# Optimization experiments

Measured on AMD Instinct MI355X. Metric: run time of the kernel, lower is better.

## Reference

```python
"""Hybrid autoregressive decoder trunk of DEPTH post-norm (DeepNorm) layers.

Every layer is a macaron sandwich:
  x <- LN(alpha*x + 0.5*SwiGLU_1(x))
  x <- LN(alpha*x + Mixer_l(x))
  x <- LN(alpha*x + 0.5*SwiGLU_2(x))
Even layers: Mixer = [Conformer convolution module || stick-breaking attention]
Odd layers:  Mixer = [RWKV-7 time mixing || multi-scale causal pooling]
Each mixer layer uses one combined input projection whose columns are split among
the head groups, and one output projection over the concatenated group outputs.
All mixing is causal (position t reads positions <= t; stick-breaking reads < t).

Input  x: (BATCH, SEQ, D_MODEL) float32
Output  : (BATCH, SEQ, D_MODEL)
"""
import jax, jax.numpy as jnp
from jax import lax

D_MODEL = 1024
BATCH = 4
SEQ = 8192
DEPTH = 2

N_EVEN = (DEPTH + 1) // 2
N_ODD = DEPTH // 2

DN_ALPHA = (2.0 * DEPTH) ** 0.25
DN_BETA = (8.0 * DEPTH) ** -0.25
LN_EPS = 1e-5

D_FF = 2816
FFN_RES = 0.5

CONV_DIM = D_MODEL // 2
CONV_WIDTH = 31
SB_HEADS = 8
SB_HEAD_DIM = 64
SB_DIM = SB_HEADS * SB_HEAD_DIM
Q_BLOCK = 128
IN0_DIM = 2 * CONV_DIM + 3 * SB_DIM
MIX0_DIM = CONV_DIM + SB_DIM

RW_HEADS = 8
RW_HEAD_DIM = 64
RW_DIM = RW_HEADS * RW_HEAD_DIM
DECAY_LORA = 64
ICLR_LORA = 64
GATE_LORA = 128
RW_IN_DIM = 3 * RW_DIM + DECAY_LORA + ICLR_LORA + GATE_LORA
RW_SPLITS = (RW_DIM, 2 * RW_DIM, 3 * RW_DIM, 3 * RW_DIM + DECAY_LORA, 3 * RW_DIM + DECAY_LORA + ICLR_LORA)
GN_EPS = RW_HEAD_DIM * 1e-5
POOL_WINDOWS = (2, 4, 8, 16)
POOL_GROUPS = 4
POOL_GROUP_DIM = 128
POOL_DIM = POOL_GROUPS * POOL_GROUP_DIM
IN1_DIM = RW_IN_DIM + POOL_DIM
MIX1_DIM = RW_DIM + POOL_DIM


def layer_norm(x, g, b, eps=LN_EPS):
    xf = x.astype(jnp.float32)
    mu = jnp.mean(xf, axis=-1, keepdims=True)
    var = jnp.mean(jnp.square(xf - mu), axis=-1, keepdims=True)
    y = (xf - mu) * lax.rsqrt(var + eps)
    return (y * g.astype(jnp.float32) + b.astype(jnp.float32)).astype(x.dtype)


def swiglu(x, w_in, w_out):
    gate, up = jnp.split(x @ w_in, 2, axis=-1)
    return (jax.nn.silu(gate) * up) @ w_out


def conformer_conv(u, w_dw, b_dw, g, b):
    a, gate = jnp.split(u, 2, axis=-1)
    h = a * jax.nn.sigmoid(gate)
    h = lax.conv_general_dilated(h, w_dw[:, None, :], window_strides=(1,),
                                 padding=[(CONV_WIDTH - 1, 0)],
                                 dimension_numbers=('NWC', 'WIO', 'NWC'),
                                 feature_group_count=CONV_DIM) + b_dw
    return jax.nn.silu(layer_norm(h, g, b))


def stick_breaking_attention(q, k, v):
    seq = q.shape[2]
    scale = SB_HEAD_DIM ** -0.5
    outs = []
    for blk in range(seq // Q_BLOCK):
        start = blk * Q_BLOCK
        end = start + Q_BLOCK
        z = jnp.einsum('bhqd,bhkd->bhqk', q[:, :, start:end], k[:, :, :end],
                       preferred_element_type=jnp.float32) * scale
        mask = jnp.arange(end)[None, :] < jnp.arange(start, end)[:, None]
        log_keep = jnp.where(mask, jax.nn.log_sigmoid(-z), 0.0)
        log_tail = lax.cumsum(log_keep, axis=3, reverse=True) - log_keep
        att = jnp.where(mask, jnp.exp(jax.nn.log_sigmoid(z) + log_tail), 0.0)
        outs.append(jnp.einsum('bhqk,bhkd->bhqd', att.astype(v.dtype), v[:, :, :end]))
    return jnp.concatenate(outs, axis=2)


def even_mixer(x, w_in, w_dw, b_dw, conv_g, conv_b, w_out):
    bsz, seq, _ = x.shape
    h = x @ w_in
    y_conv = conformer_conv(h[..., :2 * CONV_DIM], w_dw, b_dw, conv_g, conv_b)
    qkv = h[..., 2 * CONV_DIM:].reshape(bsz, seq, 3, SB_HEADS, SB_HEAD_DIM)
    qkv = jnp.transpose(qkv, (2, 0, 3, 1, 4))
    y_att = stick_breaking_attention(qkv[0], qkv[1], qkv[2])
    y_att = jnp.transpose(y_att, (0, 2, 1, 3)).reshape(bsz, seq, SB_DIM)
    return jnp.concatenate([y_conv, y_att], axis=-1) @ w_out


def token_shift(p, mu):
    p_prev = jnp.pad(p, ((0, 0), (1, 0), (0, 0)))[:, :-1]
    return p + (p_prev - p) * mu


def rwkv7_recurrence(r, w, k, v, a, b):
    bsz, seq, nh, nd = r.shape

    def step(state, inp):
        r_t, w_t, k_t, v_t, a_t, b_t = inp
        sa = jnp.einsum('bhij,bhj->bhi', state, a_t)
        state = (state * w_t[:, :, None, :] + sa[..., :, None] * b_t[..., None, :]
                 + v_t[..., :, None] * k_t[..., None, :])
        return state, jnp.einsum('bhij,bhj->bhi', state, r_t)

    xs = (jnp.moveaxis(r, 1, 0), jnp.moveaxis(w, 1, 0), jnp.moveaxis(k, 1, 0),
          jnp.moveaxis(v, 1, 0), jnp.moveaxis(a, 1, 0), jnp.moveaxis(b, 1, 0))
    state0 = jnp.zeros((bsz, nh, nd, nd), jnp.float32)
    _, y = lax.scan(step, state0, xs)
    return jnp.moveaxis(y, 0, 1)


def rwkv7_time_mix(p, mu, w0, w2, a0, a2, g2, k_k, k_a, r_k, lnx_g, lnx_b):
    bsz, seq, _ = p.shape
    f32 = jnp.float32
    p = token_shift(p, mu)
    r, k, v, w_lr, a_lr, g_lr = jnp.split(p, RW_SPLITS, axis=-1)
    log_w = -jax.nn.softplus(-(w0 + jnp.tanh(w_lr) @ w2).astype(f32)) - 0.5
    decay = jnp.exp(-jnp.exp(log_w))
    iclr = jax.nn.sigmoid((a0 + a_lr @ a2).astype(f32))
    gate = (jax.nn.sigmoid(g_lr) @ g2).astype(f32)

    def heads(t):
        return t.astype(f32).reshape(bsz, seq, RW_HEADS, RW_HEAD_DIM)

    r_h, k_h, v_h, w_h, a_h = heads(r), heads(k), heads(v), heads(decay), heads(iclr)
    kk = k_h * k_k.astype(f32)
    kk = kk * lax.rsqrt(jnp.maximum(jnp.sum(kk * kk, axis=-1, keepdims=True), 1e-24))
    k_h = k_h * (1.0 + (a_h - 1.0) * k_a.astype(f32))
    y = rwkv7_recurrence(r_h, w_h, k_h, v_h, -kk, kk * a_h)
    y = layer_norm(y, lnx_g, lnx_b, GN_EPS)
    y = y + jnp.sum(r_h * k_h * r_k.astype(f32), axis=-1, keepdims=True) * v_h
    return (y.reshape(bsz, seq, RW_DIM) * gate).astype(p.dtype)


def multiscale_pool(u, w_pool, b_pool, scale):
    bsz, seq, _ = u.shape
    ug = u.astype(jnp.float32).reshape(bsz, seq, POOL_GROUPS, POOL_GROUP_DIM)
    csum = jnp.pad(jnp.cumsum(ug, axis=1), ((0, 0), (1, 0), (0, 0), (0, 0)))
    t = jnp.arange(seq)
    outs = []
    for gi, win in enumerate(POOL_WINDOWS):
        c = csum[:, :, gi]
        lo = jnp.pad(c, ((0, 0), (win - 1, 0), (0, 0)))[:, :seq]
        count = jnp.minimum(t + 1, win).astype(jnp.float32)[None, :, None]
        outs.append((c[:, 1:] - lo) / count)
    pooled = (jnp.stack(outs, axis=2) - ug).astype(u.dtype)
    y = jnp.einsum('bsgc,gcd->bsgd', pooled, w_pool) + b_pool
    return y.reshape(bsz, seq, POOL_DIM) * scale


def odd_mixer(x, w_in, mu, w0, w2, a0, a2, g2, k_k, k_a, r_k, lnx_g, lnx_b,
              w_pool, b_pool, pool_scale, w_out):
    h = x @ w_in
    y_rw = rwkv7_time_mix(h[..., :RW_IN_DIM], mu, w0, w2, a0, a2, g2, k_k, k_a, r_k,
                          lnx_g, lnx_b)
    y_pool = multiscale_pool(h[..., RW_IN_DIM:], w_pool, b_pool, pool_scale)
    return jnp.concatenate([y_rw, y_pool], axis=-1) @ w_out


def setup_inputs(seed: int = 0) -> dict:
    key = jax.random.key(seed)
    ks = jax.random.split(key, 27)
    f32 = jnp.float32

    def nrm(k, shape, std):
        return std * jax.random.normal(k, shape, f32)

    return {
        "x": jax.random.normal(ks[0], (BATCH, SEQ, D_MODEL), f32),
        "ffn_in": nrm(ks[1], (DEPTH, 2, D_MODEL, 2 * D_FF), D_MODEL ** -0.5),
        "ffn_out": nrm(ks[2], (DEPTH, 2, D_FF, D_MODEL), DN_BETA * D_FF ** -0.5),
        "ln_g": 1.0 + nrm(ks[3], (DEPTH, 3, D_MODEL), 0.02),
        "ln_b": nrm(ks[4], (DEPTH, 3, D_MODEL), 0.02),
        "e_w_in": nrm(ks[5], (N_EVEN, D_MODEL, IN0_DIM), D_MODEL ** -0.5),
        "e_w_dw": nrm(ks[6], (N_EVEN, CONV_WIDTH, CONV_DIM), CONV_WIDTH ** -0.5),
        "e_b_dw": nrm(ks[7], (N_EVEN, CONV_DIM), 0.02),
        "e_conv_g": 1.0 + nrm(ks[8], (N_EVEN, CONV_DIM), 0.02),
        "e_conv_b": nrm(ks[9], (N_EVEN, CONV_DIM), 0.02),
        "e_w_out": nrm(ks[10], (N_EVEN, MIX0_DIM, D_MODEL), DN_BETA * MIX0_DIM ** -0.5),
        "o_w_in": nrm(ks[11], (N_ODD, D_MODEL, IN1_DIM), D_MODEL ** -0.5),
        "o_mu": jax.random.uniform(ks[12], (N_ODD, RW_IN_DIM), f32, 0.0, 1.0),
        "o_w0": jax.random.uniform(ks[13], (N_ODD, RW_DIM), f32, -6.0, -1.0),
        "o_w2": nrm(ks[14], (N_ODD, DECAY_LORA, RW_DIM), 0.1 * DECAY_LORA ** -0.5),
        "o_a0": nrm(ks[15], (N_ODD, RW_DIM), 0.1),
        "o_a2": nrm(ks[16], (N_ODD, ICLR_LORA, RW_DIM), 0.1 * ICLR_LORA ** -0.5),
        "o_g2": nrm(ks[17], (N_ODD, GATE_LORA, RW_DIM), GATE_LORA ** -0.5),
        "o_k_k": 0.85 + nrm(ks[18], (N_ODD, RW_HEADS, RW_HEAD_DIM), 0.02),
        "o_k_a": 1.0 + nrm(ks[19], (N_ODD, RW_HEADS, RW_HEAD_DIM), 0.02),
        "o_r_k": nrm(ks[20], (N_ODD, RW_HEADS, RW_HEAD_DIM), 0.1),
        "o_lnx_g": 1.0 + nrm(ks[21], (N_ODD, RW_HEADS, RW_HEAD_DIM), 0.02),
        "o_lnx_b": nrm(ks[22], (N_ODD, RW_HEADS, RW_HEAD_DIM), 0.02),
        "o_w_pool": nrm(ks[23], (N_ODD, POOL_GROUPS, POOL_GROUP_DIM, POOL_GROUP_DIM), POOL_GROUP_DIM ** -0.5),
        "o_b_pool": nrm(ks[24], (N_ODD, POOL_GROUPS, POOL_GROUP_DIM), 0.02),
        "o_pool_scale": 0.5 + nrm(ks[25], (N_ODD, POOL_DIM), 0.1),
        "o_w_out": nrm(ks[26], (N_ODD, MIX1_DIM, D_MODEL), DN_BETA * MIX1_DIM ** -0.5),
    }


def reference(x, ffn_in, ffn_out, ln_g, ln_b,
              e_w_in, e_w_dw, e_b_dw, e_conv_g, e_conv_b, e_w_out,
              o_w_in, o_mu, o_w0, o_w2, o_a0, o_a2, o_g2, o_k_k, o_k_a, o_r_k,
              o_lnx_g, o_lnx_b, o_w_pool, o_b_pool, o_pool_scale, o_w_out):
    for layer in range(DEPTH):
        f = swiglu(x, ffn_in[layer, 0], ffn_out[layer, 0])
        x = layer_norm(DN_ALPHA * x + FFN_RES * f, ln_g[layer, 0], ln_b[layer, 0])
        if layer % 2 == 0:
            i = layer // 2
            m = even_mixer(x, e_w_in[i], e_w_dw[i], e_b_dw[i], e_conv_g[i], e_conv_b[i], e_w_out[i])
        else:
            i = layer // 2
            m = odd_mixer(x, o_w_in[i], o_mu[i], o_w0[i], o_w2[i], o_a0[i], o_a2[i], o_g2[i],
                          o_k_k[i], o_k_a[i], o_r_k[i], o_lnx_g[i], o_lnx_b[i],
                          o_w_pool[i], o_b_pool[i], o_pool_scale[i], o_w_out[i])
        x = layer_norm(DN_ALPHA * x + m, ln_g[layer, 1], ln_b[layer, 1])
        f = swiglu(x, ffn_in[layer, 1], ffn_out[layer, 1])
        x = layer_norm(DN_ALPHA * x + FFN_RES * f, ln_g[layer, 2], ln_b[layer, 2])
    return x
```

## Files before the change

### kernel.hip

```cpp
#include <hip/hip_runtime.h>
#include <hip/hip_cooperative_groups.h>
#include <cstdio>
#include <cstdint>
namespace cg = cooperative_groups;
#ifndef MK_N_LAUNCHES
#define MK_N_LAUNCHES 1
#endif
namespace pg8 {
#define PG8_LAS __attribute__((address_space(3)))
typedef unsigned short bf16_t;
typedef short bf16x8 __attribute__((ext_vector_type(8)));
typedef float f32x4 __attribute__((ext_vector_type(4)));
typedef unsigned u32x4 __attribute__((ext_vector_type(4)));
constexpr int BM = 256, BK = 64, HALF = 128, HTB = HALF * BK * 2  , STAGE_BYTES = 8 * HTB, NXCD = 8, WGM = 8;

__host__ __device__ __forceinline__ int lds_byte(int r, int c) { const int st = (r >> 4) * 2 + (c >> 5), rr = r & 15, cc = c & 31, ob = rr * 64 + cc * 2; return st * 1024 + (ob ^ (((ob >> 9) & 1) << 5)); }
__host__ __device__ __forceinline__ void stage_rc(int b, int& R, int& C) { const int st = b / 1024, sb = b % 1024, swz = sb ^ (((sb >> 9) & 1) << 5); R = (st >> 1) * 16 + swz / 64; C = (st & 1) * 32 + (swz % 64) / 2; }
__host__ __device__ __forceinline__ int perm32(int rho) { const int n = rho >> 4, i = rho & 15; return 8 * (i >> 2) + 4 * n + (i & 3); }

struct Unit { int pm, pn; };
struct Gemm { const bf16_t* A; const bf16_t* Bt; int M, N, K; };

struct StaticOrder {
    int nM, nN, nwg, G, c;
// ... 168 lines not shown
            }
        }
        if constexpr (ALIGN_EPI) { if (wr == 0) PG8_BAR; }
        if constexpr (!Epi::AFTER_DRAIN) { E(acc, cur, wr, wc, fr, fq); S.done(cur); }
        if (!has_next) break;
#pragma unroll
        for (int a = 0; a < 2; ++a)
#pragma unroll
            for (int b = 0; b < 2; ++b)
#pragma unroll
                for (int m = 0; m < 4; ++m)
#pragma unroll
                    for (int n = 0; n < 2; ++n) acc[a][b][m][n] = (f32x4){0.f, 0.f, 0.f, 0.f};
        cur = nxt; cA = nA; cB = nB; ++ui;
        if constexpr (ALIGN_EPI) { if (wr == 1) PG8_BAR; }
    }
    PG8_WAIT_V(0);
    if constexpr (!ALIGN_EPI) { if (wr == 0) PG8_BAR; }
    PG8_BAR;
    if constexpr (Epi::AFTER_DRAIN) { E.fused(acc, cur, wr, wc, fr, fq, lds, wid, lane); S.done(cur); }
#undef PG8_SA
#undef PG8_SB
#undef PG8_STAGE
#undef PG8_LDA
#undef PG8_LDB
#undef PG8_MMA
#undef PG8_WAIT_V
#undef PG8_WAIT_L
#undef PG8_BAR
#undef PG8_SCHED
}
}
#define LAS __attribute__((address_space(3)))
typedef unsigned short bf16;
typedef float f32x4 __attribute__((ext_vector_type(4)));
typedef float f32x16 __attribute__((ext_vector_type(16)));
typedef short bf16x8 __attribute__((ext_vector_type(8)));
typedef unsigned v4u __attribute__((ext_vector_type(4)));
typedef unsigned v2u __attribute__((ext_vector_type(2)));
constexpr int NWAVES = 8, NTHR = 512;
constexpr int M = 32768, SEQ = 8192, D = 1024, DFF = 2816, NFF = 5632, IN0 = 2560, IN1 = 2304, RWD = 512;
constexpr float DN_ALPHA = 1.41421356237f, LN_EPS = 1e-5f, GN_EPS = 64e-5f;
constexpr size_t MiB = 1u << 20;
constexpr size_t WS_WFI = 1 * MiB, WFI_STRIDE = 11 * MiB;
constexpr size_t WS_WFO = 45 * MiB, WFO_STRIDE = 11 * MiB / 2;
constexpr size_t WS_EIN = 67 * MiB, WS_EOUT = 72 * MiB, WS_OIN = 74 * MiB, WS_OOUT = 78 * MiB + 512 * 1024;
constexpr size_t WS_XN = 90 * MiB;
constexpr size_t WS_H = 154 * MiB;
constexpr size_t WS_ARR = 298 * MiB;
constexpr size_t WS_MIX = 426 * MiB;
constexpr size_t WS_BON = 490 * MiB;
constexpr size_t WS_END = 492 * MiB;
constexpr int LDS_BYTES = 147456;
constexpr int NPH = 23;

__device__ __forceinline__ float bf2f(bf16 v) { return __uint_as_float((unsigned)v << 16); }
__device__ __forceinline__ unsigned f2bf(float f) { unsigned u = __float_as_uint(f); return (u + 0x7fffu + ((u >> 16) & 1u)) >> 16; }
__device__ __forceinline__ unsigned pk2(float lo, float hi) { return f2bf(lo) | (f2bf(hi) << 16); }
__device__ __forceinline__ float wave_sum(float v) {
#pragma unroll
    for (int o = 1; o < 64; o <<= 1) v += __shfl_xor(v, o);
    return v;
}
__device__ __forceinline__ float sigmoidf_(float x) { return 1.0f / (1.0f + __expf(-x)); }
__device__ __forceinline__ float softplusf_(float x) { return fmaxf(x, 0.f) + __logf(1.0f + __expf(-fabsf(x))); }

struct Args { const float* in[27]; float* out; unsigned char* ws; int ph_lo, ph_hi; };

__device__ __forceinline__ void transpose_item(const float* W, int K, int N, bf16* WT, int mode, LAS float* scr, int item, int lane) {
    const int nblk = N / 32, kb = item / nblk, nb = item % nblk, k0 = 64 * kb, n0 = 32 * nb;
    int d0 = n0;
    if (mode == 1) { if (n0 < DFF) d0 = (n0 >> 7) * 256 + (n0 & 127); else { const int n2 = n0 - DFF; d0 = (n2 >> 7) * 256 + 128 + (n2 & 127); } }
#pragma unroll 8
    for (int i = 0; i < 32; ++i) { const int kk = 2 * i + (lane >> 5); scr[kk * 33 + (lane & 31)] = W[(size_t)(k0 + kk) * N + n0 + (lane & 31)]; }
    asm volatile("s_waitcnt lgkmcnt(0)" ::: "memory");
    const int c = lane & 7;
#pragma unroll
    for (int j = 0; j < 4; ++j) { const int n = (lane >> 3) + 8 * j; const LAS float* s = scr + (8 * c) * 33 + n;
        v4u o; o.x = pk2(s[0 * 33], s[1 * 33]); o.y = pk2(s[2 * 33], s[3 * 33]); o.z = pk2(s[4 * 33], s[5 * 33]); o.w = pk2(s[6 * 33], s[7 * 33]);
        *(v4u*)(WT + (size_t)(d0 + n) * K + k0 + 8 * c) = o; }
    asm volatile("s_waitcnt lgkmcnt(0)" ::: "memory");
}

__device__ __forceinline__ void ln_phase(float* X, bf16* XN, const float* g, const float* b, bool write_xn, int gw, int NGW, int lane) {
    for (int m = gw; m < M; m += NGW) {
        f32x4* xr = (f32x4*)(X + (size_t)m * D) + lane;
        f32x4 v[4]; float s = 0.f;
#pragma unroll
        for (int j = 0; j < 4; ++j) { v[j] = xr[64 * j]; s += (v[j].x + v[j].y) + (v[j].z + v[j].w); }
        const float mean = wave_sum(s) * (1.f / D); float s2 = 0.f;
#pragma unroll
        for (int j = 0; j < 4; ++j) { v[j] = v[j] - mean; s2 += (v[j].x * v[j].x + v[j].y * v[j].y) + (v[j].z * v[j].z + v[j].w * v[j].w); }
        const float rstd = rsqrtf(wave_sum(s2) * (1.f / D) + LN_EPS);
        v2u* o8 = (v2u*)(XN + (size_t)m * D) + lane;
#pragma unroll
        for (int j = 0; j < 4; ++j) { const f32x4 gg = ((const f32x4*)g)[lane + 64 * j], bb = ((const f32x4*)b)[lane + 64 * j]; const f32x4 o = v[j] * rstd * gg + bb; xr[64 * j] = o;
            if (write_xn) { v2u w; w.x = pk2(o.x, o.y); w.y = pk2(o.z, o.w); o8[64 * j] = w; } }
    }
}

__device__ __forceinline__ void conv_unit(const bf16* P0, bf16* MIX, const float* wdw, const float* bdw, const float* cgam, const float* cbet, LAS float* lf, int unit, int tid, int wave, int lane) {
    const int t0g = unit * 32, tseq0 = t0g & (SEQ - 1);
    float h[62];
#pragma unroll
    for (int i = 0; i < 62; ++i) { float val = 0.f;
        if (tseq0 - 30 + i >= 0) { const size_t row = (size_t)(t0g - 30 + i); const float a = bf2f(P0[row * IN0 + tid]), g = bf2f(P0[row * IN0 + 512 + tid]); val = a * sigmoidf_(g); }
        h[i] = val; }
    float acc[32]; const float bias = bdw[tid];
#pragma unroll
    for (int tt = 0; tt < 32; ++tt) acc[tt] = bias;
#pragma unroll
    for (int j = 0; j < 31; ++j) { const float w = wdw[j * 512 + tid];
#pragma unroll
        for (int tt = 0; tt < 32; ++tt) acc[tt] = fmaf(w, h[tt + j], acc[tt]); }
#pragma unroll
    for (int tt = 0; tt < 32; ++tt) lf[tt * 512 + tid] = acc[tt];
    __syncthreads();
#pragma unroll 1
    for (int q = 0; q < 4; ++q) { const int tt = wave * 4 + q; float v[8]; float s = 0.f;
#pragma unroll
        for (int k = 0; k < 8; ++k) { v[k] = lf[tt * 512 + lane + 64 * k]; s += v[k]; }
        const float mean = wave_sum(s) * (1.f / 512.f); float s2 = 0.f;
#pragma unroll
        for (int k = 0; k < 8; ++k) { v[k] -= mean; s2 += v[k] * v[k]; }
        const float rstd = rsqrtf(wave_sum(s2) * (1.f / 512.f) + LN_EPS);
#pragma unroll
        for (int k = 0; k < 8; ++k) { const int c = lane + 64 * k; float y = v[k] * rstd * cgam[c] + cbet[c]; y = y * sigmoidf_(y); MIX[(size_t)(t0g + tt) * D + c] = (bf16)f2bf(y); } }
    __syncthreads();
}

__device__ __forceinline__ int crow(int reg, int h) { return (reg & 3) + 8 * (reg >> 2) + 4 * h; }
__device__ __forceinline__ void attn_unit(const bf16* P0, bf16* MIX, int u, int lane) {
    const int b = u >> 11, hd = (u >> 8) & 7, qb = u & 255;
    const int r = lane & 31, hh = lane >> 5;
    const size_t rowb = (size_t)b * SEQ;
    const bf16* Qp = P0 + (rowb + qb * 32 + r) * IN0 + 1024 + hd * 64 + 8 * hh;
    bf16x8 qf[4];
#pragma unroll
    for (int c = 0; c < 4; ++c) qf[c] = *(const bf16x8*)(Qp + 16 * c);
    f32x16 o0, o1;
#pragma unroll
    for (int i = 0; i < 16; ++i) { o0[i] = 0.f; o1[i] = 0.f; }
// ... 45 lines not shown
__device__ __forceinline__ void prep_unit(const bf16* P1, const OddW& W, bf16* Ar, bf16* Ae, bf16* Ak, bf16* Av, bf16* Akk, bf16* Ab, bf16* MIX, float* BON, LAS float* lf, int unit, int tid, int wave, int lane) {
    LAS float* lora = lf;
    LAS float* pooled = lf + 4096;
    const int t0g = unit * 16, tseq0 = t0g & (SEQ - 1);
#pragma unroll
    for (int k = 0; k < 8; ++k) { const int idx = tid + 512 * k, tok = idx >> 8, i = idx & 255; const size_t row = (size_t)(t0g + tok);
        const float cur = bf2f(P1[row * IN1 + 1536 + i]); const float prev = (tseq0 + tok > 0) ? bf2f(P1[(row - 1) * IN1 + 1536 + i]) : 0.f;
        const float x = cur + (prev - cur) * W.mu[1536 + i];
        lora[idx] = (i < 64) ? tanhf(x) : ((i < 128) ? x : sigmoidf_(x)); }
    const int grp = tid >> 7, win = 2 << grp;
    {
        float arr[31];
#pragma unroll
        for (int i = 0; i < 31; ++i) arr[i] = (tseq0 - 15 + i >= 0) ? bf2f(P1[(size_t)(t0g - 15 + i) * IN1 + 1792 + tid]) : 0.f;
#pragma unroll
        for (int tok = 0; tok < 16; ++tok) { float s = 0.f;
#pragma unroll
            for (int j = 0; j < 16; ++j) if (j < win) s += arr[15 + tok - j];
            const int cnt = min(tseq0 + tok + 1, win);
            pooled[tok * 512 + tid] = s / (float)cnt - arr[15 + tok]; }
    }
    __syncthreads();
    float aw[16], aa[16], ag[16], ap[16];
#pragma unroll
    for (int t = 0; t < 16; ++t) { aw[t] = 0.f; aa[t] = 0.f; ag[t] = 0.f; ap[t] = 0.f; }
#pragma unroll 1
    for (int i = 0; i < 64; i += 4) { float w[4], a[4];
#pragma unroll
        for (int e = 0; e < 4; ++e) { w[e] = W.w2[(i + e) * 512 + tid]; a[e] = W.a2[(i + e) * 512 + tid]; }
#pragma unroll
        for (int t = 0; t < 16; ++t) { const f32x4 lw = *(const LAS f32x4*)(lora + t * 256 + i), la = *(const LAS f32x4*)(lora + t * 256 + 64 + i);
            aw[t] += lw.x * w[0] + lw.y * w[1] + lw.z * w[2] + lw.w * w[3]; aa[t] += la.x * a[0] + la.y * a[1] + la.z * a[2] + la.w * a[3]; } }
#pragma unroll 1
    for (int i = 0; i < 128; i += 4) { float g[4], pw[4];
#pragma unroll
        for (int e = 0; e < 4; ++e) { g[e] = W.g2[(i + e) * 512 + tid]; pw[e] = W.wpool[(size_t)(grp * 128 + i + e) * 128 + (tid & 127)]; }
#pragma unroll
        for (int t = 0; t < 16; ++t) { const f32x4 lg = *(const LAS f32x4*)(lora + t * 256 + 128 + i), lp = *(const LAS f32x4*)(pooled + t * 512 + grp * 128 + i);
            ag[t] += lg.x * g[0] + lg.y * g[1] + lg.z * g[2] + lg.w * g[3]; ap[t] += lp.x * pw[0] + lp.y * pw[1] + lp.z * pw[2] + lp.w * pw[3]; } }
    const float mu_r = W.mu[tid], mu_k = W.mu[512 + tid], mu_v = W.mu[1024 + tid];
    const float w0c = W.w0[tid], a0c = W.a0[tid], kkc = W.k_k[tid], kac = W.k_a[tid], rkc = W.r_k[tid], bp = W.bpool[tid], ps = W.pscale[tid];
#pragma unroll
    for (int t = 0; t < 16; ++t) { const size_t row = (size_t)(t0g + t); const bool first = (tseq0 + t == 0);
        const bf16* pc = P1 + row * IN1 + tid; const bf16* pp = pc - IN1;
        const float rc = bf2f(pc[0]), kc = bf2f(pc[512]), vc = bf2f(pc[1024]);
        const float rp = first ? 0.f : bf2f(pp[0]), kp_ = first ? 0.f : bf2f(pp[512]), vp = first ? 0.f : bf2f(pp[1024]);
        const float rr = rc + (rp - rc) * mu_r, kk_ = kc + (kp_ - kc) * mu_k, vv = vc + (vp - vc) * mu_v;
        const float wl = w0c + aw[t]; const float logw = -softplusf_(-wl) - 0.5f; const float ee = __expf(logw);
        const float ic = sigmoidf_(a0c + aa[t]);
        const float kkr = kk_ * kkc; const float ss = wave_sum(kkr * kkr); const float kkn = kkr * rsqrtf(fmaxf(ss, 1e-24f));
        const float kpm = kk_ * (1.0f + (ic - 1.0f) * kac);
        const float bon = wave_sum(rr * kpm * rkc);
        const size_t o = row * RWD + tid;
        Ar[o] = (bf16)f2bf(rr); Ae[o] = (bf16)f2bf(ee); Ak[o] = (bf16)f2bf(kpm); Av[o] = (bf16)f2bf(vv); Akk[o] = (bf16)f2bf(kkn); Ab[o] = (bf16)f2bf(kkn * ic);
        MIX[row * D + tid] = (bf16)f2bf(ag[t]);
        MIX[row * D + 512 + tid] = (bf16)f2bf((ap[t] + bp) * ps);
        if (lane == 0) BON[row * 8 + wave] = bon; }
    __syncthreads();
}

#define WAVE_RED(x) do { \
    x += __int_as_float(__builtin_amdgcn_update_dpp(0, __float_as_int(x), 0xB1, 0xF, 0xF, false)); \
    x += __int_as_float(__builtin_amdgcn_update_dpp(0, __float_as_int(x), 0x4E, 0xF, 0xF, false)); \
    x += __int_as_float(__builtin_amdgcn_update_dpp(0, __float_as_int(x), 0x141, 0xF, 0xF, false)); \
    x += __int_as_float(__builtin_amdgcn_update_dpp(0, __float_as_int(x), 0x140, 0xF, 0xF, false)); \
    x += __int_as_float(__builtin_amdgcn_update_dpp(0, __float_as_int(x), 0x142, 0xA, 0xF, false)); \
    x += __int_as_float(__builtin_amdgcn_update_dpp(0, __float_as_int(x), 0x143, 0xC, 0xF, false)); } while (0)
__device__ __forceinline__ void scan_unit(const bf16* Ar, const bf16* Ae, const bf16* Ak, const bf16* Av, const bf16* Akk, const bf16* Ab, float* Y, int u, int lane) {
    const int bh = u >> 6, i = u & 63, b = bh >> 3, hd = bh & 7;
    const size_t base = (size_t)b * SEQ * RWD + hd * 64;
    const bf16 *pr = Ar + base + lane, *pe = Ae + base + lane, *pk = Ak + base + lane, *pkk = Akk + base + lane, *pb = Ab + base + lane, *pv = Av + base + i;
    float* py = Y + base + i;
    constexpr int TB = 8;
    float S = 0.f;
    bf16 nr[TB], ne[TB], nk[TB], nkk[TB], nb[TB], nv[TB];
#pragma unroll
    for (int s = 0; s < TB; ++s) { const size_t o = (size_t)s * RWD; nr[s] = pr[o]; ne[s] = pe[o]; nk[s] = pk[o]; nkk[s] = pkk[o]; nb[s] = pb[o]; nv[s] = pv[o]; }
#pragma unroll 1
    for (int blk = 0; blk < SEQ / TB; ++blk) {
        float cr[TB], cw[TB], ck[TB], ca[TB], cb[TB], cv[TB];
#pragma unroll
        for (int s = 0; s < TB; ++s) { cr[s] = bf2f(nr[s]); cw[s] = __expf(-bf2f(ne[s])); ck[s] = bf2f(nk[s]); ca[s] = -bf2f(nkk[s]); cb[s] = bf2f(nb[s]); cv[s] = bf2f(nv[s]); }
        if (blk + 1 < SEQ / TB) {
#pragma unroll
            for (int s = 0; s < TB; ++s) { const size_t o = (size_t)((blk + 1) * TB + s) * RWD; nr[s] = pr[o]; ne[s] = pe[o]; nk[s] = pk[o]; nkk[s] = pkk[o]; nb[s] = pb[o]; nv[s] = pv[o]; }
        }
#pragma unroll
        for (int s = 0; s < TB; ++s) {
            float p = S * ca[s];
            WAVE_RED(p);
            const float sa = __int_as_float(__builtin_amdgcn_readlane(__float_as_int(p), 63));
            S = fmaf(S, cw[s], fmaf(sa, cb[s], cv[s] * ck[s]));
            float q = S * cr[s];
            WAVE_RED(q);
            if (lane == 63) py[(size_t)(blk * TB + s) * RWD] = q;
        }
    }
}

__device__ __forceinline__ void post_phase(const float* Y, const bf16* Av, const float* BON, bf16* MIX, const float* lg, const float* lb, int bid, int G, int tid, int wave, int lane) {
    const float g = lg[tid], bb = lb[tid];
    for (int m = bid; m < M; m += G) {
        const float y = Y[(size_t)m * RWD + tid];
        const float mean = wave_sum(y) * (1.f / 64.f); const float d = y - mean; const float var = wave_sum(d * d) * (1.f / 64.f);
        const float yn = d * rsqrtf(var + GN_EPS) * g + bb;
        const float o = (yn + BON[(size_t)m * 8 + wave] * bf2f(Av[(size_t)m * RWD + tid])) * bf2f(MIX[(size_t)m * D + tid]);
        MIX[(size_t)m * D + tid] = (bf16)f2bf(o);
    }
}

#ifndef EN0
#define EN0 1
#endif
#ifndef EN1
#define EN1 1
#endif
#ifndef EN2
#define EN2 1
#endif
#ifndef EN3
#define EN3 1
#endif
#ifndef EN4
#define EN4 1
#endif
#ifndef EN5
#define EN5 1
#endif
#ifndef EN7
#define EN7 1
#endif
#ifndef EN8
#define EN8 1
#endif
#ifndef EN9
#define EN9 1
#endif
__global__ void __launch_bounds__(NTHR, 2) mega_fwd(Args args) {
    extern __shared__ __attribute__((aligned(16))) unsigned char lds[];
    LAS unsigned char* L = (LAS unsigned char*)lds;
    LAS float* lf = (LAS float*)lds;
    cg::grid_group grid = cg::this_grid();
    const int tid0 = threadIdx.x;
    const int G = gridDim.x, NGW = G * NWAVES;
    unsigned char* ws0 = args.ws;
    const float* x_in = args.in[0]; const float* ffn_in = args.in[1]; const float* ffn_out = args.in[2]; const float* ln_g = args.in[3]; const float* ln_b = args.in[4];

    for (int ph = args.ph_lo; ph < args.ph_hi; ++ph) {
        if (ph > args.ph_lo) grid.sync();
        int tid = tid0; asm volatile("" : "+v"(tid));
        int bid = blockIdx.x; asm volatile("" : "+s"(bid));
        unsigned char* ws = ws0; asm volatile("" : "+s"(ws));
        const int lane = tid & 63, wave = __builtin_amdgcn_readfirstlane(tid >> 6), gw = bid * NWAVES + wave;
        float* X = args.out;
        bf16* XN = (bf16*)(ws + WS_XN); bf16* H = (bf16*)(ws + WS_H); bf16* MIX = (bf16*)(ws + WS_MIX);
        bf16* PB = (bf16*)(ws + WS_H);
        float* Y = (float*)(ws + WS_H);
        bf16* Ar = (bf16*)(ws + WS_ARR); bf16* Ae = Ar + (size_t)M * RWD; bf16* Ak = Ae + (size_t)M * RWD; bf16* Av = Ak + (size_t)M * RWD;
        bf16* Akk = (bf16*)(ws + WS_XN); bf16* Ab = Akk + (size_t)M * RWD;
        float* BON = (float*)(ws + WS_BON);
        int kind, par;
        switch (ph) {
            case 0: kind = 0; par = 0; break;
            case 1: kind = 1; par = 0; break;  case 2: kind = 2; par = 0; break;  case 3: kind = 3; par = 0; break;
            case 4: kind = 4; par = 0; break;  case 5: kind = 5; par = 0; break;  case 6: kind = 6; par = 0; break;
            case 7: kind = 3; par = 1; break;  case 8: kind = 1; par = 1; break;  case 9: kind = 2; par = 1; break;
            case 10: kind = 3; par = 2; break; case 11: kind = 1; par = 2; break; case 12: kind = 2; par = 2; break;
            case 13: kind = 3; par = 3; break; case 14: kind = 4; par = 1; break; case 15: kind = 7; par = 0; break;
            case 16: kind = 8; par = 0; break; case 17: kind = 9; par = 0; break; case 18: kind = 6; par = 1; break;
            case 19: kind = 3; par = 4; break; case 20: kind = 1; par = 3; break; case 21: kind = 2; par = 3; break;
            default: kind = 3; par = 5; break;
        }
        if (kind == 0 && EN0) {
            LAS float* scr = (LAS float*)(L + wave * 16384);
            constexpr int I_FI = 16 * 176, I_FO = 44 * 32, I_EIN = 16 * 80, I_EO = 16 * 32, I_OIN = 16 * 72, I_OO = 16 * 32;
            constexpr int NIT = 4 * I_FI + 4 * I_FO + I_EIN + I_EO + I_OIN + I_OO;
            for (int it = gw; it < NIT; it += NGW) {
                int r = it;
                if (r < 4 * I_FI) { const int f = r / I_FI; transpose_item(ffn_in + (size_t)f * D * NFF, D, NFF, (bf16*)(ws + WS_WFI + f * WFI_STRIDE), 1, scr, r % I_FI, lane); continue; } r -= 4 * I_FI;
                if (r < 4 * I_FO) { const int f = r / I_FO; transpose_item(ffn_out + (size_t)f * DFF * D, DFF, D, (bf16*)(ws + WS_WFO + f * WFO_STRIDE), 0, scr, r % I_FO, lane); continue; } r -= 4 * I_FO;
                if (r < I_EIN) { transpose_item(args.in[5], D, IN0, (bf16*)(ws + WS_EIN), 0, scr, r, lane); continue; } r -= I_EIN;
                if (r < I_EO) { transpose_item(args.in[10], D, D, (bf16*)(ws + WS_EOUT), 0, scr, r, lane); continue; } r -= I_EO;
                if (r < I_OIN) { transpose_item(args.in[11], D, IN1, (bf16*)(ws + WS_OIN), 0, scr, r, lane); continue; } r -= I_OIN;
                transpose_item(args.in[26], D, D, (bf16*)(ws + WS_OOUT), 0, scr, r, lane);
            }
            for (size_t i = ((size_t)bid * NTHR + tid) * 8; i < (size_t)M * D; i += (size_t)G * NTHR * 8) {
                const f32x4 a = *(const f32x4*)(x_in + i), c = *(const f32x4*)(x_in + i + 4);
                v4u o; o.x = pk2(a.x, a.y); o.y = pk2(a.z, a.w); o.z = pk2(c.x, c.y); o.w = pk2(c.z, c.w); *(v4u*)(XN + i) = o; }
        } else if (kind == 1 && EN1) {
            pg8::Gemm g{XN, (const bf16*)(ws + WS_WFI + par * WFI_STRIDE), M, NFF, D}; pg8::StaticOrder S; S.init(M, NFF, G, bid);
            pg8::EpiSwiglu E{H, DFF};
            pg8::gemm_phase<pg8::EpiSwiglu, pg8::StaticOrder, true, true>(L, g, S, E);
        } else if ((kind == 2 || kind == 6) && EN2) {
            pg8::Gemm g; pg8::EpiRes E;
            if (kind == 2) { g = pg8::Gemm{H, (const bf16*)(ws + WS_WFO + par * WFO_STRIDE), M, D, DFF}; E = pg8::EpiRes{par == 0 ? x_in : X, X, D, DN_ALPHA, 0.5f}; }
            else { g = pg8::Gemm{MIX, (const bf16*)(ws + (par == 0 ? WS_EOUT : WS_OOUT)), M, D, D}; E = pg8::EpiRes{X, X, D, DN_ALPHA, 1.0f}; }
            pg8::StaticOrder S; S.init(M, D, G, bid);
            pg8::gemm_phase<pg8::EpiRes, pg8::StaticOrder, true, true>(L, g, S, E);
        } else if (kind == 3 && EN3) {
            ln_phase(X, XN, ln_g + par * D, ln_b + par * D, par != 5, gw, NGW, lane);
        } else if (kind == 4 && EN4) {
            const int N = par == 0 ? IN0 : IN1;
            pg8::Gemm g{XN, (const bf16*)(ws + (par == 0 ? WS_EIN : WS_OIN)), M, N, D}; pg8::StaticOrder S; S.init(M, N, G, bid);
            pg8::EpiBf16<0> E{PB, N, nullptr, 0, 0, 1.f};
            pg8::gemm_phase<pg8::EpiBf16<0>, pg8::StaticOrder, true, true>(L, g, S, E);
        } else if (kind == 5 && EN5) {
            for (int u = bid; u < M / 32; u += G) conv_unit(PB, MIX, args.in[6], args.in[7], args.in[8], args.in[9], lf, u, tid, wave, lane);
            for (int u = gw; u < 4 * 8 * 256; u += NGW) attn_unit(PB, MIX, u, lane);
        } else if (kind == 7 && EN7) {
            OddW W{args.in[12], args.in[13], args.in[14], args.in[15], args.in[16], args.in[17], args.in[18], args.in[19], args.in[20], args.in[23], args.in[24], args.in[25]};
            for (int u = bid; u < M / 16; u += G) prep_unit(PB, W, Ar, Ae, Ak, Av, Akk, Ab, MIX, BON, lf, u, tid, wave, lane);
        } else if (kind == 8 && EN8) {
            for (int u = gw; u < 4 * 8 * 64; u += NGW) scan_unit(Ar, Ae, Ak, Av, Akk, Ab, Y, u, lane);
        } else if (kind == 9 && EN9) {
            post_phase(Y, Av, BON, MIX, args.in[21], args.in[22], bid, G, tid, wave, lane);
        }
    }
}

extern "C" void kernel_launch(void* const* d_in, const int* in_sizes, int n_in, void* d_out, int out_size, void* d_ws, size_t ws_size, hipStream_t stream) {
    static int grid = 0;
    if (grid == 0) {
        if (n_in != 27 || in_sizes[0] != M * D || out_size != M * D || ws_size < WS_END) { fprintf(stderr, "kernel_launch: unexpected shapes (n_in %d, in0 %d, out %d, ws %zu)\n", n_in, n_in > 0 ? in_sizes[0] : -1, out_size, ws_size); grid = -1; return; }
        int dev = 0, cus = 0, per_cu = 0;
        (void)hipGetDevice(&dev); (void)hipDeviceGetAttribute(&cus, hipDeviceAttributeMultiprocessorCount, dev);
        if (hipFuncSetAttribute((const void*)mega_fwd, hipFuncAttributeMaxDynamicSharedMemorySize, LDS_BYTES) != hipSuccess) { fprintf(stderr, "kernel_launch: hipFuncSetAttribute failed\n"); grid = -1; return; }
        if (hipOccupancyMaxActiveBlocksPerMultiprocessor(&per_cu, (const void*)mega_fwd, NTHR, LDS_BYTES) != hipSuccess || per_cu < 1) { fprintf(stderr, "kernel_launch: occupancy query gave %d\n", per_cu); per_cu = 1; }
        (void)hipGetLastError();
        grid = cus * per_cu;
        fprintf(stderr, "kernel_launch: grid %d (cus %d x %d)\n", grid, cus, per_cu);
    }
    if (grid < 0) return;
    Args a{};
    for (int i = 0; i < 27; ++i) a.in[i] = (const float*)d_in[i];
    a.out = (float*)d_out; a.ws = (unsigned char*)d_ws;
#if MK_N_LAUNCHES == 1
    a.ph_lo = 0; a.ph_hi = NPH;
    void* kargs[] = {&a};
    hipError_t e = hipLaunchCooperativeKernel((const void*)mega_fwd, dim3(grid), dim3(NTHR), kargs, LDS_BYTES, stream);
    if (e != hipSuccess) fprintf(stderr, "cooperative launch failed: %s (grid %d)\n", hipGetErrorString(e), grid);
#else
    for (int ph = 0; ph < NPH; ++ph) { a.ph_lo = ph; a.ph_hi = ph + 1; hipLaunchKernelGGL(mega_fwd, dim3(grid), dim3(NTHR), LDS_BYTES, stream, a); }
#endif
}
```

Before: 7.040 ms.

## Replace grid.sync with hierarchical XCD barrier and repack RWKV scan

Replaces the cooperative-groups grid sync between phases with a two-level barrier: blocks first synchronise per XCD, then one block per XCD joins a global counter. The aim is to cut barrier latency and cross-die atomic traffic. The RWKV scan now handles two state columns per lane using packed bf16 loads, a permlane16 swap, and a batched transpose-style output reduction. The decay is precomputed as 1-exp(-e) in the prep stage, removing an exp from the serial loop. Risks include the spin timeout escape hatch, the extra memset of the barrier words before each launch, and probe macros left in the code.

```diff
diff --git a/kernel.hip b/kernel.hip
--- a/kernel.hip
+++ b/kernel.hip
@@ -244,7 +244,85 @@
 constexpr size_t WS_BON = 490 * MiB;
 constexpr size_t WS_END = 492 * MiB;
 constexpr int LDS_BYTES = 147456;
-constexpr int NPH = 23;
+#define XB_TMO      128
+#define XB_XCNT(j)  (256  + 64 * (j))
+#define XB_XSUB(j)  (1280 + 64 * (j))
+#define XB_XGEN(j)  (2304 + 64 * (j))
+#define XB_TOP      3328
+#define XB_TOPGEN   3392
+#define XCD_BAR_WORDS 3456
+#define XB_SPIN_CAP (1u << 18)
+
+__device__ __forceinline__ unsigned xb_ld(unsigned* p)              { return __hip_atomic_load(p, __ATOMIC_RELAXED, __HIP_MEMORY_SCOPE_AGENT); }
+__device__ __forceinline__ unsigned xb_add(unsigned* p, unsigned v) { return __hip_atomic_fetch_add(p, v, __ATOMIC_RELAXED, __HIP_MEMORY_SCOPE_AGENT); }
+__device__ __forceinline__ unsigned xb_xcc_id() { return (unsigned)__builtin_amdgcn_s_getreg((3 << 11) | 20) & 0xFu; }
+#define XB_SPIN(cond, bar) do { unsigned _sp = 0; while (cond) { __builtin_amdgcn_s_sleep(1); \
+    if ((++_sp & 255u) == 0u) { if (xb_ld(&(bar)[XB_TMO])) break; if (_sp > XB_SPIN_CAP) { atomicAdd(&(bar)[XB_TMO], 1u); break; } } } } while (0)
+
+struct XcdBarrier {
+    unsigned* bar; unsigned x;
+    volatile LAS unsigned* st;
+};
+
+__device__ __forceinline__ XcdBarrier xcd_barrier_post(unsigned* bar, volatile LAS unsigned* st) {
+    XcdBarrier b; b.bar = bar; b.x = xb_xcc_id(); b.st = st;
+    if (threadIdx.x == 0) (void)xb_add(&bar[XB_XCNT(b.x)], 1u);
+    return b;
+}
+__device__ __forceinline__ void xcd_barrier_complete(unsigned* bar, unsigned x, unsigned& nloc, unsigned& nx) {
+    const unsigned G = gridDim.x * gridDim.y * gridDim.z;
+    unsigned sum, cnt, mine, sp = 0u;
+    for (;;) {
+        sum = 0u; cnt = 0u; mine = 0u;
+#pragma unroll
+        for (unsigned j = 0; j < 16; ++j) { const unsigned c = xb_ld(&bar[XB_XCNT(j)]); sum += c; cnt += (c > 0u) ? 1u : 0u; mine = (j == x) ? c : mine; }
+        if (sum == G) break;
+        __builtin_amdgcn_s_sleep(1);
+        if ((++sp & 255u) == 0u) { if (xb_ld(&bar[XB_TMO])) break; if (sp > XB_SPIN_CAP) { atomicAdd(&bar[XB_TMO], 1u); break; } }
+    }
+    nloc = mine > 0u ? mine : 1u; nx = cnt > 0u ? cnt : 1u;
+}
+
+__device__ __forceinline__ void xcd_barrier(const XcdBarrier& b) {
+    asm volatile("s_waitcnt vmcnt(0)" ::: "memory");
+    __syncthreads();
+    if (threadIdx.x == 0) {
+        unsigned* bar = b.bar;
+        __builtin_amdgcn_s_waitcnt(0);
+        unsigned nloc = b.st[0], nx = b.st[1];
+        if (nloc == 0u) { xcd_barrier_complete(bar, b.x, nloc, nx); b.st[0] = nloc; b.st[1] = nx; }
+        const unsigned old = xb_add(&bar[XB_XSUB(b.x)], 1u);
+        const unsigned gen = old / nloc;
+        if (old + 1u == (gen + 1u) * nloc) {
+            __builtin_amdgcn_fence(__ATOMIC_RELEASE, "agent");
+            asm volatile("s_waitcnt vmcnt(0)" ::: "memory");
+            const unsigned og = xb_add(&bar[XB_TOP], 1u);
+            const unsigned tg = og / nx;
+            if (og + 1u == (tg + 1u) * nx) xb_add(&bar[XB_TOPGEN], 1u);
+            else XB_SPIN(xb_ld(&bar[XB_TOPGEN]) == tg, bar);
+            __builtin_amdgcn_fence(__ATOMIC_ACQUIRE, "agent");
+            xb_add(&bar[XB_XGEN(b.x)], 1u);
+            asm volatile("s_waitcnt vmcnt(0)" ::: "memory");
+        } else {
+            XB_SPIN(xb_ld(&bar[XB_XGEN(b.x)]) == gen, bar);
+            __builtin_amdgcn_fence(__ATOMIC_ACQUIRE, "agent");
+            asm volatile("s_waitcnt vmcnt(0)" ::: "memory");
+        }
+    }
+    __syncthreads();
+}
+
+#ifndef PROBE_LN
+#define PROBE_LN 0
+#endif
+#ifndef PROBE_SYNC
+#define PROBE_SYNC 0
+#endif
+#ifndef DUP_PH
+#define DUP_PH -1
+#define DUP_N 0
+#endif
+constexpr int NPH = 23 + DUP_N;
 
 __device__ __forceinline__ float bf2f(bf16 v) { return __uint_as_float((unsigned)v << 16); }
 __device__ __forceinline__ unsigned f2bf(float f) { unsigned u = __float_as_uint(f); return (u + 0x7fffu + ((u >> 16) & 1u)) >> 16; }
@@ -274,12 +352,12 @@
     asm volatile("s_waitcnt lgkmcnt(0)" ::: "memory");
 }
 
-__device__ __forceinline__ void ln_phase(float* X, bf16* XN, const float* g, const float* b, bool write_xn, int gw, int NGW, int lane) {
+__device__ __forceinline__ void ln_phase(const float* Xi, float* X, bf16* XN, const float* g, const float* b, bool write_xn, int gw, int NGW, int lane) {
     for (int m = gw; m < M; m += NGW) {
-        f32x4* xr = (f32x4*)(X + (size_t)m * D) + lane;
+        f32x4* xr = (f32x4*)(X + (size_t)m * D) + lane; const f32x4* xi = (const f32x4*)(Xi + (size_t)m * D) + lane;
         f32x4 v[4]; float s = 0.f;
 #pragma unroll
-        for (int j = 0; j < 4; ++j) { v[j] = xr[64 * j]; s += (v[j].x + v[j].y) + (v[j].z + v[j].w); }
+        for (int j = 0; j < 4; ++j) { v[j] = xi[64 * j]; s += (v[j].x + v[j].y) + (v[j].z + v[j].w); }
         const float mean = wave_sum(s) * (1.f / D); float s2 = 0.f;
 #pragma unroll
         for (int j = 0; j < 4; ++j) { v[j] = v[j] - mean; s2 += (v[j].x * v[j].x + v[j].y * v[j].y) + (v[j].z * v[j].z + v[j].w * v[j].w); }
@@ -431,49 +509,63 @@
         const float kpm = kk_ * (1.0f + (ic - 1.0f) * kac);
         const float bon = wave_sum(rr * kpm * rkc);
         const size_t o = row * RWD + tid;
-        Ar[o] = (bf16)f2bf(rr); Ae[o] = (bf16)f2bf(ee); Ak[o] = (bf16)f2bf(kpm); Av[o] = (bf16)f2bf(vv); Akk[o] = (bf16)f2bf(kkn); Ab[o] = (bf16)f2bf(kkn * ic);
+        Ar[o] = (bf16)f2bf(rr); Ae[o] = (bf16)f2bf(1.0f - __expf(-ee)); Ak[o] = (bf16)f2bf(kpm); Av[o] = (bf16)f2bf(vv); Akk[o] = (bf16)f2bf(kkn); Ab[o] = (bf16)f2bf(kkn * ic);
         MIX[row * D + tid] = (bf16)f2bf(ag[t]);
         MIX[row * D + 512 + tid] = (bf16)f2bf((ap[t] + bp) * ps);
         if (lane == 0) BON[row * 8 + wave] = bon; }
     __syncthreads();
 }
 
-#define WAVE_RED(x) do { \
-    x += __int_as_float(__builtin_amdgcn_update_dpp(0, __float_as_int(x), 0xB1, 0xF, 0xF, false)); \
-    x += __int_as_float(__builtin_amdgcn_update_dpp(0, __float_as_int(x), 0x4E, 0xF, 0xF, false)); \
-    x += __int_as_float(__builtin_amdgcn_update_dpp(0, __float_as_int(x), 0x141, 0xF, 0xF, false)); \
-    x += __int_as_float(__builtin_amdgcn_update_dpp(0, __float_as_int(x), 0x140, 0xF, 0xF, false)); \
-    x += __int_as_float(__builtin_amdgcn_update_dpp(0, __float_as_int(x), 0x142, 0xA, 0xF, false)); \
-    x += __int_as_float(__builtin_amdgcn_update_dpp(0, __float_as_int(x), 0x143, 0xC, 0xF, false)); } while (0)
-__device__ __forceinline__ void scan_unit(const bf16* Ar, const bf16* Ae, const bf16* Ak, const bf16* Av, const bf16* Akk, const bf16* Ab, float* Y, int u, int lane) {
-    const int bh = u >> 6, i = u & 63, b = bh >> 3, hd = bh & 7;
+typedef float f2 __attribute__((ext_vector_type(2)));
+__device__ __forceinline__ f2 unpk(unsigned d) { f2 r; r.x = __uint_as_float(d << 16); r.y = __uint_as_float(d & 0xffff0000u); return r; }
+#define DPPADD(x, ctrl) x += __int_as_float(__builtin_amdgcn_update_dpp(0, __float_as_int(x), ctrl, 0xF, 0xF, false))
+#define DPPGET(x, ctrl) __int_as_float(__builtin_amdgcn_update_dpp(0, __float_as_int(x), ctrl, 0xF, 0xF, false))
+#define SWZ(x, pat) __int_as_float(__builtin_amdgcn_ds_swizzle(__float_as_int(x), pat))
+__device__ __forceinline__ void scan_unit(const bf16* Ar, const bf16* Au, const bf16* Ak, const bf16* Av, const bf16* Akk, const bf16* Ab, float* Y, int uu, int lane) {
+    const int bh = uu >> 5, ip = uu & 31, b = bh >> 3, hd = bh & 7;
+    const int hlf = lane >> 5, cp = lane & 31, row = 2 * ip + hlf;
     const size_t base = (size_t)b * SEQ * RWD + hd * 64;
-    const bf16 *pr = Ar + base + lane, *pe = Ae + base + lane, *pk = Ak + base + lane, *pkk = Akk + base + lane, *pb = Ab + base + lane, *pv = Av + base + i;
-    float* py = Y + base + i;
-    constexpr int TB = 8;
-    float S = 0.f;
-    bf16 nr[TB], ne[TB], nk[TB], nkk[TB], nb[TB], nv[TB];
-#pragma unroll
-    for (int s = 0; s < TB; ++s) { const size_t o = (size_t)s * RWD; nr[s] = pr[o]; ne[s] = pe[o]; nk[s] = pk[o]; nkk[s] = pkk[o]; nb[s] = pb[o]; nv[s] = pv[o]; }
+    typedef const __attribute__((address_space(1))) unsigned* gcu; typedef const __attribute__((address_space(1))) bf16* gcb; typedef __attribute__((address_space(1))) float* gf;
+    gcu pr = (gcu)(Ar + base) + cp, pu = (gcu)(Au + base) + cp, pk = (gcu)(Ak + base) + cp, pkk = (gcu)(Akk + base) + cp, pb = (gcu)(Ab + base) + cp;
+    gcb pv = (gcb)(Av + base + row);
+    gf py = (gf)(Y + base + row);
+    constexpr int TB = 8, DW = RWD / 2;
+    f2 S = {0.f, 0.f};
+    unsigned nr[TB], nu[TB], nk[TB], nkk[TB], nb[TB]; bf16 nv[TB];
+#pragma unroll
+    for (int s = 0; s < TB; ++s) { const size_t o = (size_t)s * DW; nr[s] = pr[o]; nu[s] = pu[o]; nk[s] = pk[o]; nkk[s] = pkk[o]; nb[s] = pb[o]; nv[s] = pv[(size_t)s * RWD]; }
+    const bool l1 = lane & 1, l2 = lane & 2, l4 = lane & 4;
 #pragma unroll 1
     for (int blk = 0; blk < SEQ / TB; ++blk) {
-        float cr[TB], cw[TB], ck[TB], ca[TB], cb[TB], cv[TB];
-#pragma unroll
-        for (int s = 0; s < TB; ++s) { cr[s] = bf2f(nr[s]); cw[s] = __expf(-bf2f(ne[s])); ck[s] = bf2f(nk[s]); ca[s] = -bf2f(nkk[s]); cb[s] = bf2f(nb[s]); cv[s] = bf2f(nv[s]); }
+        unsigned cr[TB], cu[TB], ck[TB], ckk[TB], cb[TB]; float cv[TB];
+#pragma unroll
+        for (int s = 0; s < TB; ++s) { cr[s] = nr[s]; cu[s] = nu[s]; ck[s] = nk[s]; ckk[s] = nkk[s]; cb[s] = nb[s]; cv[s] = bf2f(nv[s]); }
         if (blk + 1 < SEQ / TB) {
 #pragma unroll
-            for (int s = 0; s < TB; ++s) { const size_t o = (size_t)((blk + 1) * TB + s) * RWD; nr[s] = pr[o]; ne[s] = pe[o]; nk[s] = pk[o]; nkk[s] = pkk[o]; nb[s] = pb[o]; nv[s] = pv[o]; }
+            for (int s = 0; s < TB; ++s) { const size_t o = (size_t)((blk + 1) * TB + s) * DW; nr[s] = pr[o]; nu[s] = pu[o]; nk[s] = pk[o]; nkk[s] = pkk[o]; nb[s] = pb[o]; nv[s] = pv[(size_t)((blk + 1) * TB + s) * RWD]; }
         }
+        float q[TB];
 #pragma unroll
         for (int s = 0; s < TB; ++s) {
-            float p = S * ca[s];
-            WAVE_RED(p);
-            const float sa = __int_as_float(__builtin_amdgcn_readlane(__float_as_int(p), 63));
-            S = fmaf(S, cw[s], fmaf(sa, cb[s], cv[s] * ck[s]));
-            float q = S * cr[s];
-            WAVE_RED(q);
-            if (lane == 63) py[(size_t)(blk * TB + s) * RWD] = q;
+            const f2 kk = unpk(ckk[s]);
+            const f2 pp = S * kk; float p = pp.x + pp.y;
+            DPPADD(p, 0xB1); DPPADD(p, 0x4E); DPPADD(p, 0x141); DPPADD(p, 0x140);
+            const auto sw = __builtin_amdgcn_permlane16_swap(__float_as_uint(p), __float_as_uint(p), false, false);
+            const float sa = -(__uint_as_float(sw[0]) + __uint_as_float(sw[1]));
+            const f2 w = 1.0f - unpk(cu[s]);
+            const f2 tmp = unpk(ck[s]) * cv[s] + unpk(cb[s]) * sa;
+            S = S * w + tmp;
+            const f2 qq = S * unpk(cr[s]); q[s] = qq.x + qq.y;
         }
+        float r1[4], r2[2];
+#pragma unroll
+        for (int m = 0; m < 4; ++m) { const float keep = l1 ? q[2 * m + 1] : q[2 * m], send = l1 ? q[2 * m] : q[2 * m + 1]; r1[m] = keep + DPPGET(send, 0xB1); }
+#pragma unroll
+        for (int n = 0; n < 2; ++n) { const float keep = l2 ? r1[2 * n + 1] : r1[2 * n], send = l2 ? r1[2 * n] : r1[2 * n + 1]; r2[n] = keep + DPPGET(send, 0x4E); }
+        float r3; { const float keep = l4 ? r2[1] : r2[0], send = l4 ? r2[0] : r2[1]; r3 = keep + SWZ(send, 0x101F); }
+        r3 += SWZ(r3, 0x201F);
+        r3 += SWZ(r3, 0x401F);
+        if (cp < 8) py[(size_t)(blk * TB + cp) * RWD] = r3;
     }
 }
 
@@ -523,15 +615,22 @@
     const int tid0 = threadIdx.x;
     const int G = gridDim.x, NGW = G * NWAVES;
     unsigned char* ws0 = args.ws;
-    const float* x_in = args.in[0]; const float* ffn_in = args.in[1]; const float* ffn_out = args.in[2]; const float* ln_g = args.in[3]; const float* ln_b = args.in[4];
-
-    for (int ph = args.ph_lo; ph < args.ph_hi; ++ph) {
-        if (ph > args.ph_lo) grid.sync();
+
+    const int ph_lo = args.ph_lo, ph_hi = args.ph_hi;
+    volatile LAS unsigned* MISC = (volatile LAS unsigned*)(L + 131072 + 512);
+    if (tid0 < 64) MISC[tid0] = 0u;
+    __syncthreads();
+    if (ph_hi - ph_lo > 1) (void)xcd_barrier_post((unsigned*)ws0, MISC + 8);
+    if (ph_lo < 0) grid.sync();
+    for (int ph = ph_lo; ph < ph_hi; ++ph) {
+        const __attribute__((address_space(4))) Args* ap = (const __attribute__((address_space(4))) Args*)__builtin_amdgcn_kernarg_segment_ptr(); asm volatile("" : "+s"(ap));
         int tid = tid0; asm volatile("" : "+v"(tid));
         int bid = blockIdx.x; asm volatile("" : "+s"(bid));
         unsigned char* ws = ws0; asm volatile("" : "+s"(ws));
         const int lane = tid & 63, wave = __builtin_amdgcn_readfirstlane(tid >> 6), gw = bid * NWAVES + wave;
-        float* X = args.out;
+        if (ph > ph_lo) { XcdBarrier xb; xb.bar = (unsigned*)ws; xb.x = xb_xcc_id(); xb.st = MISC + 8; xcd_barrier(xb); }
+        const float* x_in = ap->in[0]; const float* ffn_in = ap->in[1]; const float* ffn_out = ap->in[2]; const float* ln_g = ap->in[3]; const float* ln_b = ap->in[4];
+        float* X = ap->out;
         bf16* XN = (bf16*)(ws + WS_XN); bf16* H = (bf16*)(ws + WS_H); bf16* MIX = (bf16*)(ws + WS_MIX);
         bf16* PB = (bf16*)(ws + WS_H);
         float* Y = (float*)(ws + WS_H);
@@ -539,7 +638,8 @@
         bf16* Akk = (bf16*)(ws + WS_XN); bf16* Ab = Akk + (size_t)M * RWD;
         float* BON = (float*)(ws + WS_BON);
         int kind, par;
-        switch (ph) {
+        int oph = ph; if (DUP_PH >= 0 && ph > DUP_PH) oph = (ph - DUP_N > DUP_PH) ? ph - DUP_N : DUP_PH;
+        switch (oph) {
             case 0: kind = 0; par = 0; break;
             case 1: kind = 1; par = 0; break;  case 2: kind = 2; par = 0; break;  case 3: kind = 3; par = 0; break;
             case 4: kind = 4; par = 0; break;  case 5: kind = 5; par = 0; break;  case 6: kind = 6; par = 0; break;
@@ -558,10 +658,10 @@
                 int r = it;
                 if (r < 4 * I_FI) { const int f = r / I_FI; transpose_item(ffn_in + (size_t)f * D * NFF, D, NFF, (bf16*)(ws + WS_WFI + f * WFI_STRIDE), 1, scr, r % I_FI, lane); continue; } r -= 4 * I_FI;
                 if (r < 4 * I_FO) { const int f = r / I_FO; transpose_item(ffn_out + (size_t)f * DFF * D, DFF, D, (bf16*)(ws + WS_WFO + f * WFO_STRIDE), 0, scr, r % I_FO, lane); continue; } r -= 4 * I_FO;
-                if (r < I_EIN) { transpose_item(args.in[5], D, IN0, (bf16*)(ws + WS_EIN), 0, scr, r, lane); continue; } r -= I_EIN;
-                if (r < I_EO) { transpose_item(args.in[10], D, D, (bf16*)(ws + WS_EOUT), 0, scr, r, lane); continue; } r -= I_EO;
-                if (r < I_OIN) { transpose_item(args.in[11], D, IN1, (bf16*)(ws + WS_OIN), 0, scr, r, lane); continue; } r -= I_OIN;
-                transpose_item(args.in[26], D, D, (bf16*)(ws + WS_OOUT), 0, scr, r, lane);
+                if (r < I_EIN) { transpose_item(ap->in[5], D, IN0, (bf16*)(ws + WS_EIN), 0, scr, r, lane); continue; } r -= I_EIN;
+                if (r < I_EO) { transpose_item(ap->in[10], D, D, (bf16*)(ws + WS_EOUT), 0, scr, r, lane); continue; } r -= I_EO;
+                if (r < I_OIN) { transpose_item(ap->in[11], D, IN1, (bf16*)(ws + WS_OIN), 0, scr, r, lane); continue; } r -= I_OIN;
+                transpose_item(ap->in[26], D, D, (bf16*)(ws + WS_OOUT), 0, scr, r, lane);
             }
             for (size_t i = ((size_t)bid * NTHR + tid) * 8; i < (size_t)M * D; i += (size_t)G * NTHR * 8) {
                 const f32x4 a = *(const f32x4*)(x_in + i), c = *(const f32x4*)(x_in + i + 4);
@@ -577,22 +677,28 @@
             pg8::StaticOrder S; S.init(M, D, G, bid);
             pg8::gemm_phase<pg8::EpiRes, pg8::StaticOrder, true, true>(L, g, S, E);
         } else if (kind == 3 && EN3) {
-            ln_phase(X, XN, ln_g + par * D, ln_b + par * D, par != 5, gw, NGW, lane);
+            ln_phase(X, X, XN, ln_g + par * D, ln_b + par * D, par != 5, gw, NGW, lane);
+#if PROBE_LN
+            if (par == 0) { for (int rep = 0; rep < PROBE_LN; ++rep) { { XcdBarrier xb; xb.bar = (unsigned*)ws; xb.x = xb_xcc_id(); xb.st = MISC + 8; xcd_barrier(xb); } ln_phase(X, (float*)(ws + WS_H), (bf16*)(ws + WS_H + 128 * MiB), ln_g, ln_b, true, gw, NGW, lane); } }
+#endif
+#if PROBE_SYNC
+            if (par == 0) { for (int rep = 0; rep < PROBE_SYNC; ++rep) { XcdBarrier xb; xb.bar = (unsigned*)ws; xb.x = xb_xcc_id(); xb.st = MISC + 8; xcd_barrier(xb); } }
+#endif
         } else if (kind == 4 && EN4) {
             const int N = par == 0 ? IN0 : IN1;
             pg8::Gemm g{XN, (const bf16*)(ws + (par == 0 ? WS_EIN : WS_OIN)), M, N, D}; pg8::StaticOrder S; S.init(M, N, G, bid);
             pg8::EpiBf16<0> E{PB, N, nullptr, 0, 0, 1.f};
             pg8::gemm_phase<pg8::EpiBf16<0>, pg8::StaticOrder, true, true>(L, g, S, E);
         } else if (kind == 5 && EN5) {
-            for (int u = bid; u < M / 32; u += G) conv_unit(PB, MIX, args.in[6], args.in[7], args.in[8], args.in[9], lf, u, tid, wave, lane);
+            for (int u = bid; u < M / 32; u += G) conv_unit(PB, MIX, ap->in[6], ap->in[7], ap->in[8], ap->in[9], lf, u, tid, wave, lane);
             for (int u = gw; u < 4 * 8 * 256; u += NGW) attn_unit(PB, MIX, u, lane);
         } else if (kind == 7 && EN7) {
-            OddW W{args.in[12], args.in[13], args.in[14], args.in[15], args.in[16], args.in[17], args.in[18], args.in[19], args.in[20], args.in[23], args.in[24], args.in[25]};
+            OddW W{ap->in[12], ap->in[13], ap->in[14], ap->in[15], ap->in[16], ap->in[17], ap->in[18], ap->in[19], ap->in[20], ap->in[23], ap->in[24], ap->in[25]};
             for (int u = bid; u < M / 16; u += G) prep_unit(PB, W, Ar, Ae, Ak, Av, Akk, Ab, MIX, BON, lf, u, tid, wave, lane);
         } else if (kind == 8 && EN8) {
-            for (int u = gw; u < 4 * 8 * 64; u += NGW) scan_unit(Ar, Ae, Ak, Av, Akk, Ab, Y, u, lane);
+            if (wave < 4) for (int u = bid * 4 + wave; u < 4 * 8 * 32; u += G * 4) scan_unit(Ar, Ae, Ak, Av, Akk, Ab, Y, u, lane);
         } else if (kind == 9 && EN9) {
-            post_phase(Y, Av, BON, MIX, args.in[21], args.in[22], bid, G, tid, wave, lane);
+            post_phase(Y, Av, BON, MIX, ap->in[21], ap->in[22], bid, G, tid, wave, lane);
         }
     }
 }
@@ -614,6 +720,7 @@
     for (int i = 0; i < 27; ++i) a.in[i] = (const float*)d_in[i];
     a.out = (float*)d_out; a.ws = (unsigned char*)d_ws;
 #if MK_N_LAUNCHES == 1
+    if (hipMemsetAsync(d_ws, 0, 65536, stream) != hipSuccess) { fprintf(stderr, "kernel_launch: memset failed\n"); return; }
     a.ph_lo = 0; a.ph_hi = NPH;
     void* kargs[] = {&a};
     hipError_t e = hipLaunchCooperativeKernel((const void*)mega_fwd, dim3(grid), dim3(NTHR), kargs, LDS_BYTES, stream);
```

Measured after the change: 5.712 ms. 18.9% less time.
